# Kernel optimization log

Measured on AMD Instinct MI355X. Metric: run time of the kernel, lower is better.

Reference implementation:

```python
import jax
import jax.numpy as jnp
from jax import lax
import numpy as np

D_MODEL = 1024
BATCH = 16
SEQ = 2048
DEPTH = 2

GRID_W = 64
CTX_LEN = 256
HEAD_DIM = 64
GLA_HEADS = 4
GLA_DK = 32
GLA_DV = 64
GLA_QK = GLA_HEADS * GLA_DK
GLA_V = GLA_HEADS * GLA_DV
GLA_GATE_RANK = 16
GLA_GATE_TAU = 16.0
GLA_CHUNK = 64
GMLP_GROUPS = 4
GMLP_GDIM = 64
GMLP_WIDTH = GMLP_GROUPS * GMLP_GDIM
GMLP_CHUNK = 128
SWA_HEADS = 8
SWA_KV_HEADS = 2
SWA_REP = SWA_HEADS // SWA_KV_HEADS
SWA_Q = SWA_HEADS * HEAD_DIM
SWA_KV = SWA_KV_HEADS * HEAD_DIM
SWA_WINDOW = 128
ROPE_AXIS_DIM = HEAD_DIM // 2
ROPE_THETA = 10000.0
MIX_WIDTH = GLA_V + GMLP_WIDTH + SWA_Q
IN_SPLITS = (GLA_QK, GLA_QK, GLA_V, GLA_V, 2 * GLA_GATE_RANK, 2 * GMLP_WIDTH, SWA_Q, SWA_KV, SWA_KV)
IN_COLS = 2 * GLA_QK + 2 * GLA_V + 2 * GLA_GATE_RANK + 2 * GMLP_WIDTH + SWA_Q + 2 * SWA_KV
D_FF = -(-8 * D_MODEL // (3 * 256)) * 256


def rmsnorm(x, g, eps=1e-6):
    xf = x.astype(jnp.float32)
    y = xf * lax.rsqrt(jnp.mean(xf * xf, axis=-1, keepdims=True) + eps)
    return (y * g.astype(jnp.float32)).astype(x.dtype)


def layernorm(x, g, b, eps=1e-5):
    xf = x.astype(jnp.float32)
    mu = jnp.mean(xf, axis=-1, keepdims=True)
    xc = xf - mu
    y = xc * lax.rsqrt(jnp.mean(xc * xc, axis=-1, keepdims=True) + eps)
    return y * g.astype(jnp.float32) + b.astype(jnp.float32)


def modulate(h, shift, scale):
    return h * (1.0 + scale) + shift


def split_cols(z):
    offsets = np.cumsum(np.array(IN_SPLITS))[:-1].tolist()
    return jnp.split(z, offsets, axis=-1)


def rope_axis(x, ang):
    half = x.shape[-1] // 2
    cos = jnp.cos(ang)[:, None, :]
    sin = jnp.sin(ang)[:, None, :]
    x1, x2 = x[..., :half], x[..., half:]
    return jnp.concatenate([x1 * cos - x2 * sin, x2 * cos + x1 * sin], axis=-1)


def rope_2d(x, ang_row, ang_col):
    return jnp.concatenate([rope_axis(x[..., :ROPE_AXIS_DIM], ang_row),
                            rope_axis(x[..., ROPE_AXIS_DIM:], ang_col)], axis=-1)


def gla_heads(a, d):
    b, t = a.shape[:2]
    return a.astype(jnp.float32).reshape(b, t, GLA_HEADS, d).transpose(0, 2, 1, 3)


def gla_log_gates(code, wa2, ba):
    z = code @ wa2.astype(jnp.float32) + ba.astype(jnp.float32)
    return gla_heads(jax.nn.log_sigmoid(z) / GLA_GATE_TAU, GLA_DK)


def gla_chunk_scan(q, k, v, logg, s0):
    b, h, t, _ = q.shape
    n = t // GLA_CHUNK

    def chunks(a):
        return a.reshape(b, h, n, GLA_CHUNK, a.shape[-1]).transpose(2, 0, 1, 3, 4)

    causal = jnp.tril(jnp.ones((GLA_CHUNK, GLA_CHUNK), dtype=bool))[:, :, None]

    def step(s, inp):
        qc, kc, vc, gc = inp
        cum = jnp.cumsum(gc, axis=2)
        diff = cum[:, :, :, None, :] - cum[:, :, None, :, :]
        decay = jnp.exp(jnp.where(causal, diff, -jnp.inf))
        att = jnp.einsum('bhtd,bhsd,bhtsd->bhts', qc, kc, decay)
        o = att @ vc + jnp.einsum('bhtd,bhde->bhte', qc * jnp.exp(cum), s)
        cum_end = cum[:, :, -1:, :]
        s = jnp.exp(cum_end[:, :, 0, :])[..., None] * s + jnp.einsum(
            'bhsd,bhse->bhde', kc * jnp.exp(cum_end - cum), vc)
        return s, o

    s, o = lax.scan(step, s0, (chunks(q), chunks(k), chunks(v), chunks(logg)))
    return o.transpose(1, 2, 0, 3, 4).reshape(b, h, t, v.shape[-1]), s


def gla_mixer(zl, zc, wa2, ba, norm_g, need_ctx):
    def prep(q, k, v, code):
        cf, cb = jnp.split(code.astype(jnp.float32), 2, axis=-1)
        return (gla_heads(q, GLA_DK) * GLA_DK ** -0.5, gla_heads(k, GLA_DK), gla_heads(v, GLA_DV),
                gla_log_gates(cf, wa2[0], ba[0]), gla_log_gates(cb, wa2[1], ba[1]))

    lq, lk, lv, lgf, lgb = prep(zl[0], zl[1], zl[2], zl[4])
    cq, ck, cv, cgf, cgb = prep(zc[0], zc[1], zc[2], zc[4])
    s0 = jnp.zeros((lq.shape[0], GLA_HEADS, GLA_DK, GLA_DV), jnp.float32)
    flip = lambda a: a[:, :, ::-1]
    oc_f, s_f = gla_chunk_scan(cq, ck, cv, cgf, s0)
    oc_b, s_b = gla_chunk_scan(flip(cq), flip(ck), flip(cv), flip(cgb), s0)
    ol_f, _ = gla_chunk_scan(lq, lk, lv, lgf, s_f)
    ol_b, _ = gla_chunk_scan(flip(lq), flip(lk), flip(lv), flip(lgb), s_b)

    def finish(o, g):
        bb, _, t, _ = o.shape
        o = rmsnorm(o.transpose(0, 2, 1, 3), norm_g)
        g = g.astype(jnp.float32).reshape(bb, t, GLA_HEADS, GLA_DV)
        return (o * jax.nn.silu(g)).reshape(bb, t, GLA_V)

    y_lat = finish(ol_f + flip(ol_b), zl[3])
    y_ctx = finish(oc_f + flip(oc_b), zc[3]) if need_ctx else None
    return y_lat, y_ctx


def gmlp_mixer(z, ln_g, ln_b, ws, bs):
    zf = jax.nn.gelu(z.astype(jnp.float32), approximate=False)
    u, v = jnp.split(zf, 2, axis=-1)
    v = layernorm(v, ln_g, ln_b)
    b, t, _ = v.shape
    vb = v.reshape(b, t // GMLP_CHUNK, GMLP_CHUNK, GMLP_GROUPS, GMLP_GDIM)
    mixed = jnp.einsum('gpq,bnqgc->bnpgc', ws.astype(jnp.float32), vb) + bs.astype(jnp.float32).T[:, :, None]
    return u * mixed.reshape(b, t, GMLP_WIDTH)


def band_blocks(a):
    b, t = a.shape[:2]
    w = SWA_WINDOW
    ap = jnp.pad(a, ((0, 0), (w, w), (0, 0), (0, 0)))
    blk = ap.reshape(b, t // w + 2, w, *a.shape[2:])
    return jnp.concatenate([blk[:, :-2], blk[:, 1:-1], blk[:, 2:]], axis=2)


def swa_mixer(zl, zc, ang_row, ang_col, sink, need_ctx):
    f32 = jnp.float32
    w = SWA_WINDOW
    scale = HEAD_DIM ** -0.5
    q_l, k_l, v_l = [a.astype(f32) for a in zl]
    b, t = q_l.shape[:2]
    nb = t // w
    q_l = rope_2d(q_l.reshape(b, t, SWA_HEADS, HEAD_DIM), ang_row, ang_col) * scale
    k_l = rope_2d(k_l.reshape(b, t, SWA_KV_HEADS, HEAD_DIM), ang_row, ang_col)
    v_l = v_l.reshape(b, t, SWA_KV_HEADS, HEAD_DIM)
    n_ctx = zc[0].shape[1]
    k_c = zc[1].astype(f32).reshape(b, n_ctx, SWA_KV_HEADS, HEAD_DIM)
    v_c = zc[2].astype(f32).reshape(b, n_ctx, SWA_KV_HEADS, HEAD_DIM)
    sink = sink.astype(f32).reshape(SWA_KV_HEADS, SWA_REP)

    qb = q_l.reshape(b, nb, w, SWA_KV_HEADS, SWA_REP, HEAD_DIM)
    kb, vb = band_blocks(k_l), band_blocks(v_l)
    blk = jnp.arange(nb)[:, None, None]
    t_pos = blk * w + jnp.arange(w)[None, :, None]
    s_pos = blk * w + jnp.arange(3 * w)[None, None, :] - w
    valid = (s_pos >= 0) & (s_pos < t) & (jnp.abs(t_pos - s_pos) <= w)
    s_loc = jnp.where(valid[None, :, None, None], jnp.einsum('bnqgrd,bnkgd->bngrqk', qb, kb), -jnp.inf)
    s_ctx = jnp.einsum('bnqgrd,bkgd->bngrqk', qb, k_c)
    sink_l = sink[None, None, :, :, None, None]
    m = jnp.maximum(jnp.maximum(s_loc.max(-1, keepdims=True), s_ctx.max(-1, keepdims=True)), sink_l)
    p_loc = jnp.exp(s_loc - m)
    p_ctx = jnp.exp(s_ctx - m)
    inv = 1.0 / (p_loc.sum(-1, keepdims=True) + p_ctx.sum(-1, keepdims=True) + jnp.exp(sink_l - m))
    o = (jnp.einsum('bngrqk,bnkgd->bnqgrd', p_loc * inv, vb)
         + jnp.einsum('bngrqk,bkgd->bnqgrd', p_ctx * inv, v_c))
    y_lat = o.reshape(b, t, SWA_Q)
    if not need_ctx:
        return y_lat, None
    q_c = zc[0].astype(f32).reshape(b, n_ctx, SWA_KV_HEADS, SWA_REP, HEAD_DIM) * scale
    s = jnp.einsum('bqgrd,bkgd->bgrqk', q_c, k_c)
    sink_c = sink[None, :, :, None, None]
    mc = jnp.maximum(s.max(-1, keepdims=True), sink_c)
    p = jnp.exp(s - mc)
    p = p / (p.sum(-1, keepdims=True) + jnp.exp(sink_c - mc))
    y_ctx = jnp.einsum('bgrqk,bkgd->bqgrd', p, v_c).reshape(b, n_ctx, SWA_Q)
    return y_lat, y_ctx


def hybrid_mixer(h_lat, h_ctx, ang_row, ang_col, w_in, w_out, gla_wa2, gla_ba, gla_norm,
                 gmlp_ln_g, gmlp_ln_b, gmlp_ws, gmlp_bs, gmlp_out_g, swa_sink, swa_out_g, need_ctx):
    zl = split_cols(h_lat @ w_in)
    zc = split_cols(h_ctx @ w_in)
    a_lat, a_ctx = gla_mixer(zl[0:5], zc[0:5], gla_wa2, gla_ba, gla_norm, need_ctx)
    c_lat, c_ctx = swa_mixer(zl[6:9], zc[6:9], ang_row, ang_col, swa_sink, need_ctx)

    def merge(a_out, z_gm, c_out, dtype):
        b_out = rmsnorm(gmlp_mixer(z_gm, gmlp_ln_g, gmlp_ln_b, gmlp_ws, gmlp_bs), gmlp_out_g)
        cat = jnp.concatenate([a_out, b_out, rmsnorm(c_out, swa_out_g)], axis=-1)
        return cat.astype(dtype) @ w_out

    y_lat = merge(a_lat, zl[5], c_lat, h_lat.dtype)
    y_ctx = merge(a_ctx, zc[5], c_ctx, h_ctx.dtype) if need_ctx else None
    return y_lat, y_ctx


def swiglu(h, w_gu, w_down):
    g, u = jnp.split(h @ w_gu, 2, axis=-1)
    return (jax.nn.silu(g) * u) @ w_down


def setup_inputs(seed: int = 0) -> dict:
    key = jax.random.key(seed)
    ks = jax.random.split(key, 32)
    f32 = jnp.float32

    def nrm(k, shape, scale):
        return jax.random.normal(k, shape, f32) * scale

    def gain(k, shape):
        return 1.0 + 0.05 * jax.random.normal(k, shape, f32)

    d = D_MODEL
    return {
        'x': nrm(ks[0], (BATCH, SEQ, d), 1.0),
        'c': nrm(ks[1], (BATCH, d), 1.0),
        'ctx': nrm(ks[2], (BATCH, CTX_LEN, d), 1.0),
        'c_ctx': nrm(ks[3], (d,), 1.0),
        'mod_w': nrm(ks[4], (DEPTH, d, 6 * d), 0.5 * d ** -0.5),
        'mod_b': nrm(ks[5], (DEPTH, 6 * d), 0.01),
        'n1_pre': gain(ks[6], (DEPTH, d)),
        'n1_post': gain(ks[7], (DEPTH, d)),
        'n2_pre': gain(ks[8], (DEPTH, d)),
        'n2_post': gain(ks[9], (DEPTH, d)),
        'w_in': nrm(ks[10], (DEPTH, d, IN_COLS), d ** -0.5),
        'w_out': nrm(ks[11], (DEPTH, MIX_WIDTH, d), MIX_WIDTH ** -0.5),
        'gla_wa2': nrm(ks[12], (DEPTH, 2, GLA_GATE_RANK, GLA_QK), GLA_GATE_RANK ** -0.5),
        'gla_ba': nrm(ks[13], (DEPTH, 2, GLA_QK), 0.1),
        'gla_norm': gain(ks[14], (DEPTH, GLA_DV)),
        'gmlp_ln_g': gain(ks[15], (DEPTH, GMLP_WIDTH)),
        'gmlp_ln_b': nrm(ks[16], (DEPTH, GMLP_WIDTH), 0.02),
        'gmlp_ws': nrm(ks[17], (DEPTH, GMLP_GROUPS, GMLP_CHUNK, GMLP_CHUNK), GMLP_CHUNK ** -0.5),
        'gmlp_bs': 1.0 + nrm(ks[18], (DEPTH, GMLP_GROUPS, GMLP_CHUNK), 0.02),
        'gmlp_out_g': gain(ks[19], (DEPTH, GMLP_WIDTH)),
        'swa_sink': nrm(ks[20], (DEPTH, SWA_HEADS), 0.5),
# ... rest of the reference not shown
```

## Files before the change

kernel.hip:

```cpp
#include <hip/hip_runtime.h>
#include <hip/hip_cooperative_groups.h>
#include <cstdio>
namespace cg = cooperative_groups;

#ifndef MK_ONE_LAUNCH
#define MK_ONE_LAUNCH 1
#endif

#define DI __device__ __forceinline__
typedef unsigned short u16;
using bf16x8 = __attribute__((ext_vector_type(8))) short;
using f32x4 = __attribute__((ext_vector_type(4))) float;
#define MFMA16(a, b, c) __builtin_amdgcn_mfma_f32_16x16x32_bf16((a), (b), (c), 0, 0, 0)

constexpr int NT = 256;
constexpr int DM = 1024;
constexpr int NB = 16;
constexpr int TL = 2048;
constexpr int TC = 256;
constexpr int M_LAT = NB * TL;
constexpr int M_CTX = NB * TC;
constexpr int M_ALL = M_LAT + M_CTX;
constexpr int ZW = 2304;
constexpr int IN_COLS = 2080;
constexpr int DFF = 2816;
constexpr int ZQ = 0, ZK = 128, ZV = 256, ZOG = 512, ZGU = 768, ZGV = 1024, ZSQ = 1280, ZSK = 1792, ZSV = 1920, ZGF = 2048, ZGB = 2176;
constexpr int NSLOT = 36;
constexpr int SMEM_BYTES = 73728;

struct Params {
  const float *x, *c, *ctx, *c_ctx, *mod_w, *mod_b, *n1_pre, *n1_post, *n2_pre, *n2_post, *w_in, *w_out,
      *gla_wa2, *gla_ba, *gla_norm, *gmlp_ln_g, *gmlp_ln_b, *gmlp_ws, *gmlp_bs, *gmlp_out_g, *swa_sink, *swa_out_g,
      *ffn_w_gu, *ffn_w_down;
  float* out;
  u16 *WinT, *WoutT, *WguT, *WdT;
  float *mod, *rope;
  u16 *h, *z, *cat, *y, *act;
  float *xc, *L, *Dd;
};

DI u16 f2bf(float f) { unsigned u = __float_as_uint(f); u += 0x7fffu + ((u >> 16) & 1u); return (u16)(u >> 16); }
DI float bf2f(u16 h) { return __uint_as_float(((unsigned)h) << 16); }
DI unsigned pack2(float a, float b) { return (unsigned)f2bf(a) | ((unsigned)f2bf(b) << 16); }
DI float wave_sum(float v) {
#pragma unroll
  for (int o = 32; o >= 1; o >>= 1) v += __shfl_xor(v, o);
  return v;
}
DI float silu_f(float x) { return x / (1.f + __expf(-x)); }
DI float gelu_f(float x) { return 0.5f * x * (1.f + erff(x * 0.70710678118654752f)); }
DI float logsigmoid_f(float z) { return fminf(z, 0.f) - log1pf(__expf(-fabsf(z))); }
DI void unpack8(const uint4& v, float* f) {
  f[0] = __uint_as_float(v.x << 16); f[1] = __uint_as_float(v.x & 0xffff0000u);
  f[2] = __uint_as_float(v.y << 16); f[3] = __uint_as_float(v.y & 0xffff0000u);
  f[4] = __uint_as_float(v.z << 16); f[5] = __uint_as_float(v.z & 0xffff0000u);
  f[6] = __uint_as_float(v.w << 16); f[7] = __uint_as_float(v.w & 0xffff0000u);
}

DI int colmap_win(int n) { return n < 768 ? n : n + 32; }
DI int colmap_gu(int n) { int blk = n >> 4, w = n & 15; return (blk >> 1) * 16 + w + ((blk & 1) ? DFF : 0); }

template <int CM>
DI void transpose_tile(const float* __restrict__ src, int ld_src, int k0, int n0, u16* __restrict__ dst, int K, float* tile) {
  const int tid = threadIdx.x;
  {
    const int j = tid & 63, i0 = tid >> 6;
    const int n = n0 + j;
    const int col = CM == 1 ? colmap_win(n) : (CM == 2 ? colmap_gu(n) : n);
#pragma unroll
    for (int ii = 0; ii < 16; ++ii) {
      const int k = i0 + 4 * ii;
      tile[k * 65 + j] = src[(size_t)(k0 + k) * ld_src + col];
    }
  }
  __syncthreads();
  {
    const int kk = tid & 63, nn0 = tid >> 6;
#pragma unroll
    for (int ii = 0; ii < 16; ++ii) {
      const int n = nn0 + 4 * ii;
      dst[(size_t)(n0 + n) * K + k0 + kk] = f2bf(tile[kk * 65 + n]);
    }
  }
  __syncthreads();
}

DI void phase_prep(const Params& p, char* smem) {
  float* sf = (float*)smem;
  const int tid = threadIdx.x, lane = tid & 63, wave = tid >> 6;
  constexpr int N_TR_L = 512 + 256 + 1408 + 704;
  constexpr int N_TR = 2 * N_TR_L;
  constexpr int N_FOLD = 64, N_MOD = 192, N_ROPE = 256;
  constexpr int N_ALL = N_TR + N_FOLD + N_MOD + N_ROPE;
  for (int item = blockIdx.x; item < N_ALL; item += gridDim.x) {
    if (item < N_TR) {
      const int l = item / N_TR_L;
      int r = item - l * N_TR_L;
      if (r < 512) {
        transpose_tile<1>(p.w_in + (size_t)l * DM * IN_COLS, IN_COLS, (r >> 5) * 64, (r & 31) * 64, p.WinT + (size_t)l * ZW * DM, DM, sf);
      } else if (r < 768) {
        r -= 512;
        transpose_tile<0>(p.w_out + (size_t)l * DM * DM, DM, (r >> 4) * 64, (r & 15) * 64, p.WoutT + (size_t)l * DM * DM, DM, sf);
      } else if (r < 2176) {
        r -= 768;
        transpose_tile<2>(p.ffn_w_gu + (size_t)l * DM * 2 * DFF, 2 * DFF, (r / 88) * 64, (r % 88) * 64, p.WguT + (size_t)l * 2 * DFF * DM, DM, sf);
      } else {
        r -= 2176;
        transpose_tile<0>(p.ffn_w_down + (size_t)l * DFF * DM, DM, (r >> 4) * 64, (r & 15) * 64, p.WdT + (size_t)l * DM * DFF, DFF, sf);
      }
    } else if (item < N_TR + N_FOLD) {
      const int idx = item - N_TR;
      const int l = idx >> 5, dir = (idx >> 4) & 1, k0 = (idx & 15) * 64;
      float* wa = sf;
      float* cd = sf + 2048;
      const float* wa2 = p.gla_wa2 + (size_t)(l * 2 + dir) * 16 * 128;
      for (int i = tid; i < 2048; i += NT) wa[i] = wa2[i];
      for (int i = tid; i < 1024; i += NT) {
        const int kk = i >> 4, r = i & 15;
        cd[kk * 17 + r] = p.w_in[(size_t)l * DM * IN_COLS + (size_t)(k0 + kk) * IN_COLS + 768 + dir * 16 + r];
      }
      __syncthreads();
      const int kk = tid & 63, jg = tid >> 6;
      u16* dst = p.WinT + (size_t)l * ZW * DM;
      for (int jj = 0; jj < 32; ++jj) {
        const int j = jg * 32 + jj;
        float s = 0.f;
#pragma unroll
        for (int r = 0; r < 16; ++r) s += cd[kk * 17 + r] * wa[r * 128 + j];
        dst[(size_t)(ZGF + dir * 128 + j) * DM + k0 + kk] = f2bf(s);
      }
      __syncthreads();
    } else if (item < N_TR + N_FOLD + N_MOD) {
      const int cgi = item - N_TR - N_FOLD;
      const int gc = cgi * 64 + lane;
      const int l = gc / 6144, n = gc - l * 6144;
      for (int i = tid; i < 17 * 1024; i += NT) {
        const float v = i < 16 * 1024 ? p.c[i] : p.c_ctx[i - 16 * 1024];
        sf[i] = silu_f(v);
      }
      __syncthreads();
      float acc[17];
#pragma unroll
      for (int r = 0; r < 17; ++r) acc[r] = 0.f;
      const float* W = p.mod_w + (size_t)l * DM * 6144 + n;
      const int kb = wave * 256;
#pragma unroll 4
      for (int k = kb; k < kb + 256; ++k) {
        const float wv = W[(size_t)k * 6144];
#pragma unroll
        for (int r = 0; r < 17; ++r) acc[r] += sf[r * 1024 + k] * wv;
      }
      __syncthreads();
#pragma unroll
      for (int r = 0; r < 17; ++r) sf[(wave * 17 + r) * 64 + lane] = acc[r];
      __syncthreads();
      for (int o = tid; o < 17 * 64; o += NT) {
        const int r = o >> 6, ln = o & 63;
        const float s = sf[(0 * 17 + r) * 64 + ln] + sf[(1 * 17 + r) * 64 + ln] + sf[(2 * 17 + r) * 64 + ln] + sf[(3 * 17 + r) * 64 + ln];
        const int nn = cgi * 64 + ln - l * 6144;
        p.mod[(size_t)(l * 17 + r) * 6144 + nn] = s + p.mod_b[l * 6144 + nn];
      }
      __syncthreads();
    } else {
      const int idx = item - N_TR - N_FOLD - N_MOD;
      const int e = idx * 256 + tid;
      const int t = e >> 5, f = e & 31;
      const int fi = f & 15;
      const float inv = powf(10000.f, -(float)(2 * fi) / 32.f);
      const float pos = f < 16 ? (float)(t >> 6) : (float)(t & 63);
      const float ang = pos * inv;
      p.rope[e * 2 + 0] = cosf(ang);
      p.rope[e * 2 + 1] = sinf(ang);
    }
  }
}

DI void phase_rows(const Params& p, int mode, int Mrows, bool first_layer_input, int l_in, int gate_idx, const float* gpost,
                   bool write_h, int l_out, int sh_idx, const float* gpre) {
  const int tid = threadIdx.x, lane = tid & 63, wave = tid >> 6;
  for (int row = blockIdx.x * 4 + wave; row < Mrows; row += gridDim.x * 4) {
    const bool lat = row < M_LAT;
    const int mrow = lat ? (row >> 11) : 16;
    const float* xin;
    float* xout;
    if (lat) {
      xin = (first_layer_input ? p.x : p.out) + (size_t)row * DM;
      xout = p.out + (size_t)row * DM;
    } else {
      xin = (first_layer_input ? p.ctx : p.xc) + (size_t)(row - M_LAT) * DM;
      xout = p.xc + (size_t)(row - M_LAT) * DM;
    }
    float4 xv[4];
#pragma unroll
    for (int i = 0; i < 4; ++i) xv[i] = *(const float4*)(xin + lane * 4 + 256 * i);
    if (mode == 1) {
      const u16* yr = p.y + (size_t)row * DM;
      float4 yv[4];
      float ss = 0.f;
#pragma unroll
      for (int i = 0; i < 4; ++i) {
        const uint2 u = *(const uint2*)(yr + lane * 4 + 256 * i);
        yv[i].x = __uint_as_float(u.x << 16); yv[i].y = __uint_as_float(u.x & 0xffff0000u);
        yv[i].z = __uint_as_float(u.y << 16); yv[i].w = __uint_as_float(u.y & 0xffff0000u);
        ss += yv[i].x * yv[i].x + yv[i].y * yv[i].y + yv[i].z * yv[i].z + yv[i].w * yv[i].w;
      }
      ss = wave_sum(ss);
      const float rstd = rsqrtf(ss * (1.f / DM) + 1e-6f);
      const float* gate = p.mod + (size_t)(l_in * 17 + mrow) * 6144 + gate_idx * 1024;
#pragma unroll
      for (int i = 0; i < 4; ++i) {
        const int c0 = lane * 4 + 256 * i;
        const float4 g = *(const float4*)(gpost + c0);
        const float4 gt = *(const float4*)(gate + c0);
        xv[i].x += gt.x * (yv[i].x * rstd * g.x);
        xv[i].y += gt.y * (yv[i].y * rstd * g.y);
        xv[i].z += gt.z * (yv[i].z * rstd * g.z);
        xv[i].w += gt.w * (yv[i].w * rstd * g.w);
        *(float4*)(xout + c0) = xv[i];
      }
    }
    if (write_h) {
      float ss = 0.f;
#pragma unroll
      for (int i = 0; i < 4; ++i) ss += xv[i].x * xv[i].x + xv[i].y * xv[i].y + xv[i].z * xv[i].z + xv[i].w * xv[i].w;
      ss = wave_sum(ss);
      const float rstd = rsqrtf(ss * (1.f / DM) + 1e-6f);
      const float* sh = p.mod + (size_t)(l_out * 17 + mrow) * 6144 + sh_idx * 1024;
      const float* sc = sh + 1024;
      u16* hr = p.h + (size_t)row * DM;
#pragma unroll
      for (int i = 0; i < 4; ++i) {
        const int c0 = lane * 4 + 256 * i;
        const float4 g = *(const float4*)(gpre + c0);
        const float4 a = *(const float4*)(sh + c0);
        const float4 s = *(const float4*)(sc + c0);
        uint2 o;
        o.x = pack2(xv[i].x * rstd * g.x * (1.f + s.x) + a.x, xv[i].y * rstd * g.y * (1.f + s.y) + a.y);
        o.y = pack2(xv[i].z * rstd * g.z * (1.f + s.z) + a.z, xv[i].w * rstd * g.w * (1.f + s.w) + a.w);
        *(uint2*)(hr + c0) = o;
      }
    }
  }
}

template <int EPI>
DI void phase_gemm(const u16* __restrict__ A, const u16* __restrict__ Bt, int M, int N, int K, u16* __restrict__ C, int ldc, char* smem) {
  const int tid = threadIdx.x, lane = tid & 63, wave = tid >> 6;
  const int wm = wave >> 1, wn = wave & 1;
  const int l15 = lane & 15, lq = lane >> 4;
  constexpr int LDS_ROW = 72;
  u16* sA = (u16*)smem;
  u16* sB = sA + 2 * 128 * LDS_ROW;
  const int tiles_n = N >> 7;
  const int ntiles = (M >> 7) * tiles_n;
  const int nk = K >> 6;
  for (int tile = blockIdx.x; tile < ntiles; tile += gridDim.x) {
    const int tm = tile / tiles_n, tn = tile - tm * tiles_n;
    const u16* Ag = A + (size_t)(tm * 128) * K;
    const u16* Bg = Bt + (size_t)(tn * 128) * K;
    uint4 ra[4], rb[4];
#pragma unroll
    for (int i = 0; i < 4; ++i) {
      const int c = tid + 256 * i, r = c >> 3, kc = c & 7;
      ra[i] = *(const uint4*)(Ag + (size_t)r * K + kc * 8);
      rb[i] = *(const uint4*)(Bg + (size_t)r * K + kc * 8);
    }
#pragma unroll
    for (int i = 0; i < 4; ++i) {
      const int c = tid + 256 * i, r = c >> 3, kc = c & 7;
      *(uint4*)(sA + r * LDS_ROW + kc * 8) = ra[i];
      *(uint4*)(sB + r * LDS_ROW + kc * 8) = rb[i];
    }
    __syncthreads();
    f32x4 acc[4][4];
#pragma unroll
    for (int i = 0; i < 4; ++i)
#pragma unroll
      for (int j = 0; j < 4; ++j) acc[i][j] = f32x4{0.f, 0.f, 0.f, 0.f};
    for (int kt = 0; kt < nk; ++kt) {
      const bool more = kt + 1 < nk;
      if (more) {
        const int ko = (kt + 1) * 64;
#pragma unroll
        for (int i = 0; i < 4; ++i) {
          const int c = tid + 256 * i, r = c >> 3, kc = c & 7;
          ra[i] = *(const uint4*)(Ag + (size_t)r * K + ko + kc * 8);
          rb[i] = *(const uint4*)(Bg + (size_t)r * K + ko + kc * 8);
        }
      }
      const u16* a_s = sA + (kt & 1) * 128 * LDS_ROW + (wm * 64 + l15) * LDS_ROW + lq * 8;
      const u16* b_s = sB + (kt & 1) * 128 * LDS_ROW + (wn * 64 + l15) * LDS_ROW + lq * 8;
#pragma unroll
      for (int ks = 0; ks < 2; ++ks) {
        bf16x8 af[4], bfr[4];
#pragma unroll
        for (int i = 0; i < 4; ++i) af[i] = *(const bf16x8*)(a_s + i * 16 * LDS_ROW + ks * 32);
#pragma unroll
        for (int j = 0; j < 4; ++j) bfr[j] = *(const bf16x8*)(b_s + j * 16 * LDS_ROW + ks * 32);
#pragma unroll
        for (int i = 0; i < 4; ++i)
#pragma unroll
          for (int j = 0; j < 4; ++j) acc[i][j] = MFMA16(af[i], bfr[j], acc[i][j]);
      }
      if (more) {
        u16* dA = sA + ((kt + 1) & 1) * 128 * LDS_ROW;
        u16* dB = sB + ((kt + 1) & 1) * 128 * LDS_ROW;
#pragma unroll
        for (int i = 0; i < 4; ++i) {
          const int c = tid + 256 * i, r = c >> 3, kc = c & 7;
          *(uint4*)(dA + r * LDS_ROW + kc * 8) = ra[i];
          *(uint4*)(dB + r * LDS_ROW + kc * 8) = rb[i];
        }
      }
      __syncthreads();
    }
    const int row0 = tm * 128 + wm * 64 + lq * 4;
    if (EPI == 0) {
      const int col0 = tn * 128 + wn * 64 + l15;
#pragma unroll
      for (int i = 0; i < 4; ++i)
#pragma unroll
        for (int j = 0; j < 4; ++j)
#pragma unroll
          for (int r = 0; r < 4; ++r)
            C[(size_t)(row0 + i * 16 + r) * ldc + col0 + j * 16] = f2bf(acc[i][j][r]);
    } else {
      const int col0 = tn * 64 + wn * 32 + l15;
#pragma unroll
      for (int i = 0; i < 4; ++i)
#pragma unroll
        for (int jj = 0; jj < 2; ++jj)
#pragma unroll
          for (int r = 0; r < 4; ++r) {
            const float g = acc[i][2 * jj][r], u = acc[i][2 * jj + 1][r];
            C[(size_t)(row0 + i * 16 + r) * ldc + col0 + jj * 16] = f2bf(silu_f(g) * u);
          }
    }
  }
}

DI void swa_item(const Params& p, int layer, int item, bool ctxq, char* smem) {
  const int tid = threadIdx.x, lane = tid & 63, wave = tid >> 6;
  const int l15 = lane & 15, lq = lane >> 4;
  u16* Ks = (u16*)smem;
  u16* Vt = Ks + 128 * 72;
  u16* Ps = Vt + 64 * 136;
  u16* Pw = Ps + wave * 32 * 136;
  const int hq = item & 7;
  const int g = hq >> 2;
  int b, n;
  if (!ctxq) { n = (item >> 3) & 15; b = item >> 7; } else { n = (item >> 3) & 1; b = item >> 4; }
  const int qrow0 = (ctxq ? (M_LAT + b * TC + n * 128) : (b * TL + n * 128)) + wave * 32;
  const int ctxrow0 = M_LAT + b * TC;
  bf16x8 Q[2][2];
#pragma unroll
  for (int rt = 0; rt < 2; ++rt)
#pragma unroll
    for (int ks = 0; ks < 2; ++ks) {
      const int row = qrow0 + rt * 16 + l15;
      const int sub = lq * 8;
      const u16* zr = p.z + (size_t)row * ZW + ZSQ + hq * 64 + ks * 32;
      float own[8], par[8], o[8];
      unpack8(*(const uint4*)(zr + sub), own);
      if (!ctxq) {
        unpack8(*(const uint4*)(zr + (sub ^ 16)), par);
        const int t = n * 128 + wave * 32 + rt * 16 + l15;
        const float* rp = p.rope + ((size_t)t * 32 + ks * 16 + (sub & 8)) * 2;
#pragma unroll
        for (int e = 0; e < 8; ++e) {
          const float cs = rp[e * 2], sn = rp[e * 2 + 1];
          o[e] = (sub < 16) ? (own[e] * cs - par[e] * sn) : (own[e] * cs + par[e] * sn);
        }
      } else {
#pragma unroll
        for (int e = 0; e < 8; ++e) o[e] = own[e];
      }
      uint4 pk;
      pk.x = pack2(o[0] * 0.125f, o[1] * 0.125f); pk.y = pack2(o[2] * 0.125f, o[3] * 0.125f);
      pk.z = pack2(o[4] * 0.125f, o[5] * 0.125f); pk.w = pack2(o[6] * 0.125f, o[7] * 0.125f);
      Q[rt][ks] = __builtin_bit_cast(bf16x8, pk);
    }
  const float sink = p.swa_sink[layer * 8 + hq];
  float mrun[2][4], lrun[2][4];
  f32x4 O[2][4];
#pragma unroll
  for (int rt = 0; rt < 2; ++rt) {
#pragma unroll
    for (int j = 0; j < 4; ++j) { mrun[rt][j] = sink; lrun[rt][j] = 1.f; }
#pragma unroll
    for (int dt = 0; dt < 4; ++dt) O[rt][dt] = f32x4{0.f, 0.f, 0.f, 0.f};
  }
  for (int kt = (ctxq ? 3 : 0); kt < 5; ++kt) {
    int krow0; bool latk = kt < 3; int nk = 0;
    if (latk) {
      nk = n + kt - 1;
      if (nk < 0 || nk > 15) continue;
      krow0 = b * TL + nk * 128;
    } else {
      krow0 = ctxrow0 + (kt - 3) * 128;
    }
    __syncthreads();
#pragma unroll 1
    for (int i = 0; i < 4; ++i) {
      const int c = tid + 256 * i, j = c >> 3, ch = c & 7;
      const u16* zr = p.z + (size_t)(krow0 + j) * ZW;
      {
        const uint4 ownv = *(const uint4*)(zr + ZSK + g * 64 + ch * 8);
        uint4 outv = ownv;
        if (latk) {
          float own[8], par[8], o[8];
          unpack8(ownv, own);
          unpack8(*(const uint4*)(zr + ZSK + g * 64 + (ch ^ 2) * 8), par);
          const int t = nk * 128 + j;
          const float* rp = p.rope + ((size_t)t * 32 + (ch >> 2) * 16 + (ch & 1) * 8) * 2;
#pragma unroll
          for (int e = 0; e < 8; ++e) {
            const float cs = rp[e * 2], sn = rp[e * 2 + 1];
            o[e] = ((ch & 2) == 0) ? (own[e] * cs - par[e] * sn) : (own[e] * cs + par[e] * sn);
          }
          outv.x = pack2(o[0], o[1]); outv.y = pack2(o[2], o[3]); outv.z = pack2(o[4], o[5]); outv.w = pack2(o[6], o[7]);
        }
        *(uint4*)(Ks + j * 72 + ch * 8) = outv;
      }
      {
        const uint4 vv = *(const uint4*)(zr + ZSV + g * 64 + ch * 8);
        u16* vt = Vt + (ch * 8) * 136 + j;
        vt[0 * 136] = (u16)(vv.x & 0xffff); vt[1 * 136] = (u16)(vv.x >> 16);
        vt[2 * 136] = (u16)(vv.y & 0xffff); vt[3 * 136] = (u16)(vv.y >> 16);
        vt[4 * 136] = (u16)(vv.z & 0xffff); vt[5 * 136] = (u16)(vv.z >> 16);
        vt[6 * 136] = (u16)(vv.w & 0xffff); vt[7 * 136] = (u16)(vv.w >> 16);
      }
    }
    __syncthreads();
    f32x4 S[2][8];
#pragma unroll
    for (int ct = 0; ct < 8; ++ct) {
      const bf16x8 k0 = *(const bf16x8*)(Ks + (ct * 16 + l15) * 72 + lq * 8);
      const bf16x8 k1 = *(const bf16x8*)(Ks + (ct * 16 + l15) * 72 + 32 + lq * 8);
#pragma unroll
      for (int rt = 0; rt < 2; ++rt) {
        f32x4 s = f32x4{0.f, 0.f, 0.f, 0.f};
        s = MFMA16(Q[rt][0], k0, s);
        s = MFMA16(Q[rt][1], k1, s);
        S[rt][ct] = s;
      }
    }
    if (kt == 0 || kt == 2) {
#pragma unroll
      for (int rt = 0; rt < 2; ++rt)
#pragma unroll
        for (int ct = 0; ct < 8; ++ct)
#pragma unroll
          for (int j = 0; j < 4; ++j) {
            const int qi = wave * 32 + rt * 16 + lq * 4 + j;
            const int kj = ct * 16 + l15;
            const bool valid = (kt == 0) ? (kj >= qi) : (kj <= qi);
            if (!valid) S[rt][ct][j] = -1e30f;
          }
    }
#pragma unroll
    for (int rt = 0; rt < 2; ++rt)
#pragma unroll
      for (int j = 0; j < 4; ++j) {
        float mx = S[rt][0][j];
#pragma unroll
        for (int ct = 1; ct < 8; ++ct) mx = fmaxf(mx, S[rt][ct][j]);
        mx = fmaxf(mx, __shfl_xor(mx, 1)); mx = fmaxf(mx, __shfl_xor(mx, 2));
        mx = fmaxf(mx, __shfl_xor(mx, 4)); mx = fmaxf(mx, __shfl_xor(mx, 8));
        const float mnew = fmaxf(mrun[rt][j], mx);
        const float alpha = __expf(mrun[rt][j] - mnew);
        mrun[rt][j] = mnew;
        float rs = 0.f;
#pragma unroll
        for (int ct = 0; ct < 8; ++ct) {
          const float pv = __expf(S[rt][ct][j] - mnew);
          S[rt][ct][j] = pv;
          rs += pv;
        }
        rs += __shfl_xor(rs, 1); rs += __shfl_xor(rs, 2); rs += __shfl_xor(rs, 4); rs += __shfl_xor(rs, 8);
        lrun[rt][j] = lrun[rt][j] * alpha + rs;
#pragma unroll
        for (int dt = 0; dt < 4; ++dt) O[rt][dt][j] *= alpha;
#pragma unroll
        for (int ct = 0; ct < 8; ++ct) Pw[(rt * 16 + lq * 4 + j) * 136 + ct * 16 + l15] = f2bf(S[rt][ct][j]);
      }
    __syncthreads();
#pragma unroll
    for (int kk = 0; kk < 4; ++kk) {
      bf16x8 pf[2], vf[4];
#pragma unroll
      for (int rt = 0; rt < 2; ++rt) pf[rt] = *(const bf16x8*)(Pw + (rt * 16 + l15) * 136 + kk * 32 + lq * 8);
#pragma unroll
      for (int dt = 0; dt < 4; ++dt) vf[dt] = *(const bf16x8*)(Vt + (dt * 16 + l15) * 136 + kk * 32 + lq * 8);
#pragma unroll
      for (int rt = 0; rt < 2; ++rt)
#pragma unroll
        for (int dt = 0; dt < 4; ++dt) O[rt][dt] = MFMA16(pf[rt], vf[dt], O[rt][dt]);
    }
  }
#pragma unroll
  for (int rt = 0; rt < 2; ++rt)
#pragma unroll
    for (int j = 0; j < 4; ++j) {
      const float inv = 1.f / lrun[rt][j];
      const int row = qrow0 + rt * 16 + lq * 4 + j;
#pragma unroll
      for (int dt = 0; dt < 4; ++dt) p.cat[(size_t)row * DM + 512 + hq * 64 + dt * 16 + l15] = f2bf(O[rt][dt][j] * inv);
    }
  __syncthreads();
}

DI void gmlp_item(const Params& p, int layer, int ci, char* smem) {
  const int tid = threadIdx.x, lane = tid & 63, wave = tid >> 6;
  const int l15 = lane & 15, lq = lane >> 4;
  u16* vT = (u16*)smem;
  float* rowss = (float*)(smem + 256 * 136 * 2);
  const int grow0 = ci * 128;
  const float* lng = p.gmlp_ln_g + layer * 256;
  const float* lnb = p.gmlp_ln_b + layer * 256;
  for (int i = 0; i < 32; ++i) {
    const int pr = wave * 32 + i;
    const u16* zr = p.z + (size_t)(grow0 + pr) * ZW + ZGV + lane * 4;
    const uint2 u = *(const uint2*)zr;
    float v[4];
    v[0] = gelu_f(__uint_as_float(u.x << 16)); v[1] = gelu_f(__uint_as_float(u.x & 0xffff0000u));
    v[2] = gelu_f(__uint_as_float(u.y << 16)); v[3] = gelu_f(__uint_as_float(u.y & 0xffff0000u));
    const float mean = wave_sum(v[0] + v[1] + v[2] + v[3]) * (1.f / 256.f);
    float q = 0.f;
#pragma unroll
    for (int e = 0; e < 4; ++e) { v[e] -= mean; q += v[e] * v[e]; }
    q = wave_sum(q) * (1.f / 256.f);
    const float rstd = rsqrtf(q + 1e-5f);
#pragma unroll
    for (int e = 0; e < 4; ++e) {
      const int c = lane * 4 + e;
      vT[c * 136 + pr] = f2bf(v[e] * rstd * lng[c] + lnb[c]);
    }
  }
  __syncthreads();
  const int g = wave;
  const float* ws = p.gmlp_ws + (size_t)(layer * 4 + g) * 128 * 128;
  const float* bs = p.gmlp_bs + (size_t)(layer * 4 + g) * 128;
  const float* og = p.gmlp_out_g + layer * 256;
  for (int half = 0; half < 2; ++half) {
    f32x4 acc[4][4];
#pragma unroll
    for (int rt = 0; rt < 4; ++rt)
#pragma unroll
      for (int ct = 0; ct < 4; ++ct) acc[rt][ct] = f32x4{0.f, 0.f, 0.f, 0.f};
#pragma unroll 1
    for (int ks = 0; ks < 4; ++ks) {
      bf16x8 vf[4];
#pragma unroll
      for (int ct = 0; ct < 4; ++ct) vf[ct] = *(const bf16x8*)(vT + (g * 64 + ct * 16 + l15) * 136 + ks * 32 + lq * 8);
#pragma unroll
      for (int rt = 0; rt < 4; ++rt) {
        const float* wr = ws + (size_t)(half * 64 + rt * 16 + l15) * 128 + ks * 32 + lq * 8;
        const float4 w0 = *(const float4*)wr, w1 = *(const float4*)(wr + 4);
        uint4 pk;
        pk.x = pack2(w0.x, w0.y); pk.y = pack2(w0.z, w0.w); pk.z = pack2(w1.x, w1.y); pk.w = pack2(w1.z, w1.w);
        const bf16x8 af = __builtin_bit_cast(bf16x8, pk);
#pragma unroll
        for (int ct = 0; ct < 4; ++ct) acc[rt][ct] = MFMA16(af, vf[ct], acc[rt][ct]);
      }
    }
#pragma unroll
    for (int rt = 0; rt < 4; ++rt)
#pragma unroll
      for (int j = 0; j < 4; ++j) {
        const int pr = half * 64 + rt * 16 + lq * 4 + j;
        const float bias = bs[pr];
        const u16* zr = p.z + (size_t)(grow0 + pr) * ZW + ZGU + g * 64 + l15;
        float ss = 0.f;
#pragma unroll
        for (int ct = 0; ct < 4; ++ct) {
          const float u = gelu_f(bf2f(zr[ct * 16]));
          const float val = u * (acc[rt][ct][j] + bias);
          acc[rt][ct][j] = val;
          ss += val * val;
        }
        ss += __shfl_xor(ss, 1); ss += __shfl_xor(ss, 2); ss += __shfl_xor(ss, 4); ss += __shfl_xor(ss, 8);
        if (l15 == 0) rowss[g * 128 + pr] = ss;
      }
    __syncthreads();
#pragma unroll
    for (int rt = 0; rt < 4; ++rt)
#pragma unroll
      for (int j = 0; j < 4; ++j) {
        const int pr = half * 64 + rt * 16 + lq * 4 + j;
        const float tot = rowss[pr] + rowss[128 + pr] + rowss[256 + pr] + rowss[384 + pr];
        const float rstd = rsqrtf(tot * (1.f / 256.f) + 1e-6f);
#pragma unroll
        for (int ct = 0; ct < 4; ++ct) {
          const int c = g * 64 + ct * 16 + l15;
          p.cat[(size_t)(grow0 + pr) * DM + 256 + c] = f2bf(acc[rt][ct][j] * rstd * og[c]);
        }
      }
  }
  __syncthreads();
}

DI int gla_row(int b, int c, int s) { return c < 4 ? (M_LAT + b * TC + c * 64 + s) : (b * TL + (c - 4) * 64 + s); }
DI int gla_slot(int c, int dir) { return dir == 0 ? c : (c < 4 ? 3 - c : 39 - c); }

DI void gla_cum(const Params& p, int layer, int b, int h, int c, int dir, float* cum) {
  const int tid = threadIdx.x, lane = tid & 63, wave = tid >> 6;
  {
    const int s = tid >> 2, d0 = (tid & 3) * 8;
    const u16* zr = p.z + (size_t)gla_row(b, c, s) * ZW + (dir ? ZGB : ZGF) + h * 32 + d0;
    float zf[8];
    unpack8(*(const uint4*)zr, zf);
    const float* ba = p.gla_ba + (size_t)(layer * 2 + dir) * 128 + h * 32 + d0;
#pragma unroll
    for (int e = 0; e < 8; ++e) cum[s * 32 + d0 + e] = logsigmoid_f(zf[e] + ba[e]) * (1.f / 16.f);
  }
  __syncthreads();
  {
    const int s = dir ? 63 - lane : lane;
#pragma unroll
    for (int dd = 0; dd < 8; ++dd) {
      const int d = wave * 8 + dd;
      float v = cum[s * 32 + d];
#pragma unroll
      for (int off = 1; off < 64; off <<= 1) {
        const float t = __shfl_up(v, off);
        if (lane >= off) v += t;
      }
      cum[s * 32 + d] = v;
    }
  }
  __syncthreads();
}

DI void gla_a_item(const Params& p, int layer, int item, char* smem) {
  const int tid = threadIdx.x;
  float* cum = (float*)smem;
  float* kt = cum + 2048;
  float* vs = kt + 2112;
  const int c = item % NSLOT, h = (item / NSLOT) & 3, b = item / (NSLOT * 4);
  for (int i = tid; i < 512; i += NT) {
    const int s = i >> 3, ch = i & 7;
    float f[8];
    unpack8(*(const uint4*)(p.z + (size_t)gla_row(b, c, s) * ZW + ZV + h * 64 + ch * 8), f);
#pragma unroll
    for (int e = 0; e < 8; ++e) vs[s * 64 + ch * 8 + e] = f[e];
  }
  for (int dir = 0; dir < 2; ++dir) {
    gla_cum(p, layer, b, h, c, dir, cum);
    const int send = dir ? 0 : 63;
    {
      const int s = tid >> 2, d0 = (tid & 3) * 8;
      float kf[8];
      unpack8(*(const uint4*)(p.z + (size_t)gla_row(b, c, s) * ZW + ZK + h * 32 + d0), kf);
#pragma unroll
      for (int e = 0; e < 8; ++e) kt[s * 33 + d0 + e] = kf[e] * __expf(cum[send * 32 + d0 + e] - cum[s * 32 + d0 + e]);
    }
    const size_t sidx = ((size_t)((b * 4 + h) * 2 + dir) * NSLOT + gla_slot(c, dir));
    if (tid < 32) p.Dd[sidx * 32 + tid] = __expf(cum[send * 32 + tid]);
    __syncthreads();
    {
      const int d = tid >> 3, e0 = (tid & 7) * 8;
      float acc[8];
#pragma unroll
      for (int e = 0; e < 8; ++e) acc[e] = 0.f;
      for (int s = 0; s < 64; ++s) {
        const float a = kt[s * 33 + d];
        const float4 v0 = *(const float4*)(vs + s * 64 + e0), v1 = *(const float4*)(vs + s * 64 + e0 + 4);
        acc[0] += a * v0.x; acc[1] += a * v0.y; acc[2] += a * v0.z; acc[3] += a * v0.w;
        acc[4] += a * v1.x; acc[5] += a * v1.y; acc[6] += a * v1.z; acc[7] += a * v1.w;
      }
      float* Lp = p.L + sidx * 2048 + d * 64 + e0;
      *(float4*)Lp = make_float4(acc[0], acc[1], acc[2], acc[3]);
      *(float4*)(Lp + 4) = make_float4(acc[4], acc[5], acc[6], acc[7]);
    }
    __syncthreads();
  }
}

DI void phase_gla_b(const Params& p) {
  const int total = NB * 4 * 2 * 2048;
  for (int idx = blockIdx.x * NT + threadIdx.x; idx < total; idx += gridDim.x * NT) {
    const int chain = idx >> 11, de = idx & 2047, d = de >> 6;
    float S = 0.f;
    float* Lp = p.L + (size_t)chain * NSLOT * 2048 + de;
    const float* Dp = p.Dd + (size_t)chain * NSLOT * 32 + d;
    for (int sl = 0; sl < NSLOT; ++sl) {
      const float loc = Lp[(size_t)sl * 2048];
      Lp[(size_t)sl * 2048] = S;
      S = Dp[sl * 32] * S + loc;
    }
  }
}

DI void gla_c_item(const Params& p, int layer, int item, char* smem) {
  const int tid = threadIdx.x;
  float* cum = (float*)smem;
  float* qt = cum + 2048;
  float* kt = qt + 2112;
  float* vs = kt + 2112;
  float* att = vs + 4096;
  float* Ss = att + 4160;
  const int c = item % NSLOT, h = (item / NSLOT) & 3, b = item / (NSLOT * 4);
  for (int i = tid; i < 512; i += NT) {
    const int s = i >> 3, ch = i & 7;
    float f[8];
    unpack8(*(const uint4*)(p.z + (size_t)gla_row(b, c, s) * ZW + ZV + h * 64 + ch * 8), f);
#pragma unroll
    for (int e = 0; e < 8; ++e) vs[s * 64 + ch * 8 + e] = f[e];
  }
  const int t = tid >> 2, sg = tid & 3, e0 = sg * 16;
  float o[16];
#pragma unroll
  for (int e = 0; e < 16; ++e) o[e] = 0.f;
  for (int dir = 0; dir < 2; ++dir) {
    gla_cum(p, layer, b, h, c, dir, cum);
    {
      const int s = tid >> 2, d0 = (tid & 3) * 8;
      const u16* zr = p.z + (size_t)gla_row(b, c, s) * ZW + h * 32 + d0;
      float qf[8], kf[8];
      unpack8(*(const uint4*)(zr + ZQ), qf);
      unpack8(*(const uint4*)(zr + ZK), kf);
#pragma unroll
      for (int e = 0; e < 8; ++e) {
        const float cv = cum[s * 32 + d0 + e];
        qt[s * 33 + d0 + e] = qf[e] * 0.17677669529663687f * __expf(cv);
        kt[s * 33 + d0 + e] = kf[e] * __expf(-cv);
      }
      const size_t sidx = ((size_t)((b * 4 + h) * 2 + dir) * NSLOT + gla_slot(c, dir));
      const float* Lp = p.L + sidx * 2048;
      *(float4*)(Ss + tid * 8) = *(const float4*)(Lp + tid * 8);
      *(float4*)(Ss + tid * 8 + 4) = *(const float4*)(Lp + tid * 8 + 4);
    }
    __syncthreads();
    {
      float qr[32];
#pragma unroll
      for (int d = 0; d < 32; ++d) qr[d] = qt[t * 33 + d];
#pragma unroll 1
      for (int i = 0; i < 16; ++i) {
        const int s = sg * 16 + i;
        float a = 0.f;
#pragma unroll
        for (int d = 0; d < 32; ++d) a += qr[d] * kt[s * 33 + d];
        const bool valid = dir ? (s >= t) : (s <= t);
        a = valid ? a : 0.f;
        if (dir == 0) att[t * 65 + s] = a; else att[t * 65 + s] += a;
      }
#pragma unroll 2
      for (int d = 0; d < 32; ++d) {
        const float a = qr[d];
        const float* sp = Ss + d * 64 + e0;
#pragma unroll
        for (int e = 0; e < 16; e += 4) {
          const float4 v = *(const float4*)(sp + e);
          o[e] += a * v.x; o[e + 1] += a * v.y; o[e + 2] += a * v.z; o[e + 3] += a * v.w;
        }
      }
    }
    __syncthreads();
  }
#pragma unroll 2
  for (int s = 0; s < 64; ++s) {
    const float a = att[t * 65 + s];
    const float* vp = vs + s * 64 + e0;
#pragma unroll
    for (int e = 0; e < 16; e += 4) {
      const float4 v = *(const float4*)(vp + e);
      o[e] += a * v.x; o[e + 1] += a * v.y; o[e + 2] += a * v.z; o[e + 3] += a * v.w;
    }
  }
  float ss = 0.f;
#pragma unroll
  for (int e = 0; e < 16; ++e) ss += o[e] * o[e];
  ss += __shfl_xor(ss, 1); ss += __shfl_xor(ss, 2);
  const float rstd = rsqrtf(ss * (1.f / 64.f) + 1e-6f);
  const int row = gla_row(b, c, t);
  const u16* ogp = p.z + (size_t)row * ZW + ZOG + h * 64 + e0;
  float og[16];
  unpack8(*(const uint4*)ogp, og);
  unpack8(*(const uint4*)(ogp + 8), og + 8);
  const float* gn = p.gla_norm + layer * 64 + e0;
  unsigned pk[8];
#pragma unroll
  for (int e = 0; e < 16; e += 2)
    pk[e >> 1] = pack2(o[e] * rstd * gn[e] * silu_f(og[e]), o[e + 1] * rstd * gn[e + 1] * silu_f(og[e + 1]));
  u16* cp = p.cat + (size_t)row * DM + h * 64 + e0;
  *(uint4*)cp = make_uint4(pk[0], pk[1], pk[2], pk[3]);
  *(uint4*)(cp + 8) = make_uint4(pk[4], pk[5], pk[6], pk[7]);
  __syncthreads();
}

DI void swa_norm_rows(const Params& p, int layer, int Mrows) {
  const int tid = threadIdx.x, lane = tid & 63, wave = tid >> 6;
  const float* g = p.swa_out_g + layer * 512 + lane * 8;
  for (int row = blockIdx.x * 4 + wave; row < Mrows; row += gridDim.x * 4) {
    u16* cp = p.cat + (size_t)row * DM + 512 + lane * 8;
    float f[8];
    unpack8(*(const uint4*)cp, f);
    float ss = 0.f;
#pragma unroll
    for (int e = 0; e < 8; ++e) ss += f[e] * f[e];
    ss = wave_sum(ss);
    const float rstd = rsqrtf(ss * (1.f / 512.f) + 1e-6f);
    uint4 o;
    o.x = pack2(f[0] * rstd * g[0], f[1] * rstd * g[1]); o.y = pack2(f[2] * rstd * g[2], f[3] * rstd * g[3]);
    o.z = pack2(f[4] * rstd * g[4], f[5] * rstd * g[5]); o.w = pack2(f[6] * rstd * g[6], f[7] * rstd * g[7]);
    *(uint4*)cp = o;
  }
}

DI void phase_mix_a(const Params& p, int layer, char* smem) {
  const bool need_ctx = layer == 0;
  const int n_swa = 2048, n_swac = need_ctx ? 256 : 0, n_gm = need_ctx ? 288 : 256, n_gla = NB * 4 * NSLOT;
  const int total = n_swa + n_swac + n_gm + n_gla;
  for (int item = blockIdx.x; item < total; item += gridDim.x) {
    int it = item;
    if (it < n_swa) { swa_item(p, layer, it, false, smem); continue; }
    it -= n_swa;
    if (it < n_swac) { swa_item(p, layer, it, true, smem); continue; }
    it -= n_swac;
    if (it < n_gm) { gmlp_item(p, layer, it, smem); continue; }
    it -= n_gm;
    gla_a_item(p, layer, it, smem);
  }
}

DI void phase_mix_c(const Params& p, int layer, char* smem) {
  const bool need_ctx = layer == 0;
  const int n_gla = NB * 4 * NSLOT;
  for (int item = blockIdx.x; item < n_gla; item += gridDim.x) {
    const int c = item % NSLOT;
    if (!need_ctx && c < 4) continue;
    gla_c_item(p, layer, item, smem);
  }
  swa_norm_rows(p, layer, need_ctx ? M_ALL : M_LAT);
}

constexpr int N_STEPS = 2 + 2 * 9;

DI void run_step(const Params& p, int step, char* smem) {
  if (step == 0) { phase_prep(p, smem); return; }
  if (step == 1) { phase_rows(p, 0, M_ALL, true, 0, 0, nullptr, true, 0, 0, p.n1_pre); return; }
  const int l = (step - 2) / 9, ph = (step - 2) % 9;
  const int Mo = l == 0 ? M_ALL : M_LAT;
  switch (ph) {
    case 0: phase_gemm<0>(p.h, p.WinT + (size_t)l * ZW * DM, M_ALL, ZW, DM, p.z, ZW, smem); break;
    case 1: phase_mix_a(p, l, smem); break;
    case 2: phase_gla_b(p); break;
    case 3: phase_mix_c(p, l, smem); break;
    case 4: phase_gemm<0>(p.cat, p.WoutT + (size_t)l * DM * DM, Mo, DM, DM, p.y, DM, smem); break;
    case 5: phase_rows(p, 1, Mo, l == 0, l, 2, p.n1_post + l * DM, true, l, 3, p.n2_pre + l * DM); break;
    case 6: phase_gemm<1>(p.h, p.WguT + (size_t)l * 2 * DFF * DM, Mo, 2 * DFF, DM, p.act, DFF, smem); break;
    case 7: phase_gemm<0>(p.act, p.WdT + (size_t)l * DM * DFF, Mo, DM, DFF, p.y, DM, smem); break;
    case 8: phase_rows(p, 1, Mo, false, l, 5, p.n2_post + l * DM, l == 0, l + 1, 0, p.n1_pre + (l + 1 < 2 ? l + 1 : 1) * DM); break;
  }
}

template <int S>
DI void run_one(const Params& p, int step_begin, int step_end, char* smem) {
  if (step_begin <= S && S < step_end) {
    run_step(p, S, smem);
    if (S + 1 < step_end) cg::this_grid().sync();
  }
}

__global__ void __launch_bounds__(NT, 2) fwd_kernel(Params p_unused, int step_begin, int step_end) {
  __shared__ __attribute__((aligned(16))) char smem[SMEM_BYTES];
  const Params& p = *(const Params*)__builtin_amdgcn_kernarg_segment_ptr();
  run_one<0>(p, step_begin, step_end, smem);  run_one<1>(p, step_begin, step_end, smem);
  run_one<2>(p, step_begin, step_end, smem);  run_one<3>(p, step_begin, step_end, smem);
  run_one<4>(p, step_begin, step_end, smem);  run_one<5>(p, step_begin, step_end, smem);
  run_one<6>(p, step_begin, step_end, smem);  run_one<7>(p, step_begin, step_end, smem);
  run_one<8>(p, step_begin, step_end, smem);  run_one<9>(p, step_begin, step_end, smem);
  run_one<10>(p, step_begin, step_end, smem); run_one<11>(p, step_begin, step_end, smem);
  run_one<12>(p, step_begin, step_end, smem); run_one<13>(p, step_begin, step_end, smem);
  run_one<14>(p, step_begin, step_end, smem); run_one<15>(p, step_begin, step_end, smem);
  run_one<16>(p, step_begin, step_end, smem); run_one<17>(p, step_begin, step_end, smem);
  run_one<18>(p, step_begin, step_end, smem); run_one<19>(p, step_begin, step_end, smem);
}

extern "C" void kernel_launch(void* const* d_in, const int* in_sizes, int n_in, void* d_out, int out_size, void* d_ws,
                              size_t ws_size, hipStream_t stream) {
  static int grid_blocks = 0;
  if (!grid_blocks) {
    int dev = 0, cus = 0, per_cu = 0;
    hipGetDevice(&dev);
    hipDeviceGetAttribute(&cus, hipDeviceAttributeMultiprocessorCount, dev);
    hipOccupancyMaxActiveBlocksPerMultiprocessor(&per_cu, fwd_kernel, NT, 0);
    if (per_cu < 1) per_cu = 1;
    if (per_cu > 2) per_cu = 2;
    grid_blocks = cus * per_cu;
  }
  Params p{};
  const float** fp = (const float**)&p;
  for (int i = 0; i < 24; ++i) fp[i] = (const float*)d_in[i];
  p.out = (float*)d_out;
  char* w = (char*)d_ws;
  size_t off = 0;
  auto take = [&](size_t bytes) { char* r = w + off; off += (bytes + 255) & ~(size_t)255; return r; };
  p.WinT = (u16*)take((size_t)2 * ZW * DM * 2);
  p.WoutT = (u16*)take((size_t)2 * DM * DM * 2);
  p.WguT = (u16*)take((size_t)2 * 2 * DFF * DM * 2);
  p.WdT = (u16*)take((size_t)2 * DM * DFF * 2);
  p.mod = (float*)take((size_t)2 * 17 * 6144 * 4);
  p.rope = (float*)take((size_t)TL * 32 * 2 * 4);
  p.h = (u16*)take((size_t)M_ALL * DM * 2);
  p.z = (u16*)take((size_t)M_ALL * ZW * 2);
  p.cat = (u16*)take((size_t)M_ALL * DM * 2);
  p.act = p.z;
  p.y = (u16*)take((size_t)M_ALL * DM * 2);
  p.xc = (float*)take((size_t)M_CTX * DM * 4);
  p.L = (float*)take((size_t)NB * 4 * 2 * NSLOT * 2048 * 4);
  p.Dd = (float*)take((size_t)NB * 4 * 2 * NSLOT * 32 * 4);
  if (off > ws_size) { fprintf(stderr, "workspace too small: need %zu have %zu\n", off, ws_size); return; }
#if MK_ONE_LAUNCH
  int sb = 0, se = N_STEPS;
  void* args[] = {&p, &sb, &se};
  hipError_t e = hipLaunchCooperativeKernel((void*)fwd_kernel, dim3(grid_blocks), dim3(NT), args, 0, stream);
  if (e != hipSuccess) fprintf(stderr, "cooperative launch failed: %s (grid %d)\n", hipGetErrorString(e), grid_blocks);
#else
  for (int s = 0; s < N_STEPS; ++s) fwd_kernel<<<grid_blocks, NT, 0, stream>>>(p, s, s + 1);
#endif
}
```

Measured before the change: 5.390 ms.

## Replace cooperative-groups grid sync with hierarchical per-XCD atomic barrier

Adds a two-level grid barrier: blocks first count arrivals within their own XCD (read from a hardware register), and the last arriver of each XCD then joins a top-level counter across XCDs. This replaces cg::this_grid().sync() between the 19 phase boundaries, so that most atomic traffic stays within an XCD and less cross-die contention happens at each sync. It adds a memset of the barrier words before launch, spin loops with a timeout escape, and correctness risk if the memory fences or the per-XCD counts are wrong.

```diff
diff --git a/kernel.hip b/kernel.hip
--- a/kernel.hip
+++ b/kernel.hip
@@ -37,6 +37,7 @@
   float *mod, *rope;
   u16 *h, *z, *cat, *y, *act;
   float *xc, *L, *Dd;
+  unsigned* bar;
 };
 
 DI u16 f2bf(float f) { unsigned u = __float_as_uint(f); u += 0x7fffu + ((u >> 16) & 1u); return (u16)(u >> 16); }
@@ -836,6 +837,69 @@
   swa_norm_rows(p, layer, need_ctx ? M_ALL : M_LAT);
 }
 
+
+#define XB_TMO      128
+#define XB_XCNT(j)  (256  + 64 * (j))
+#define XB_XSUB(j)  (1280 + 64 * (j))
+#define XB_XGEN(j)  (2304 + 64 * (j))
+#define XB_TOP      3328
+#define XB_TOPGEN   3392
+#define XCD_BAR_WORDS 3456
+#define XB_SPIN_CAP (1u << 22)
+#define LAS __attribute__((address_space(3)))
+DI unsigned xb_ld(unsigned* p) { return __hip_atomic_load(p, __ATOMIC_RELAXED, __HIP_MEMORY_SCOPE_AGENT); }
+DI unsigned xb_add(unsigned* p, unsigned v) { return __hip_atomic_fetch_add(p, v, __ATOMIC_RELAXED, __HIP_MEMORY_SCOPE_AGENT); }
+DI unsigned xb_xcc_id() { return (unsigned)__builtin_amdgcn_s_getreg((3 << 11) | 20) & 0xFu; }
+#define XB_SPIN(cond, bar) do { unsigned _sp = 0; while (cond) { __builtin_amdgcn_s_sleep(1); \
+    if ((++_sp & 255u) == 0u) { if (xb_ld(&(bar)[XB_TMO])) break; if (_sp > XB_SPIN_CAP) { atomicAdd(&(bar)[XB_TMO], 1u); break; } } } } while (0)
+struct XcdBarrier { unsigned* bar; unsigned x; volatile LAS unsigned* st; };
+DI XcdBarrier xcd_barrier_post(unsigned* bar, volatile LAS unsigned* st) {
+  XcdBarrier b; b.bar = bar; b.x = xb_xcc_id(); b.st = st;
+  if (threadIdx.x == 0) (void)xb_add(&bar[XB_XCNT(b.x)], 1u);
+  return b;
+}
+DI void xcd_barrier_complete(unsigned* bar, unsigned x, unsigned& nloc, unsigned& nx) {
+  const unsigned G = gridDim.x * gridDim.y * gridDim.z;
+  unsigned sum, cnt, mine, sp = 0u;
+  for (;;) {
+    sum = 0u; cnt = 0u; mine = 0u;
+#pragma unroll
+    for (unsigned j = 0; j < 16; ++j) { const unsigned c = xb_ld(&bar[XB_XCNT(j)]); sum += c; cnt += (c > 0u) ? 1u : 0u; mine = (j == x) ? c : mine; }
+    if (sum == G) break;
+    __builtin_amdgcn_s_sleep(1);
+    if ((++sp & 255u) == 0u) { if (xb_ld(&bar[XB_TMO])) break; if (sp > XB_SPIN_CAP) { atomicAdd(&bar[XB_TMO], 1u); break; } }
+  }
+  nloc = mine > 0u ? mine : 1u; nx = cnt > 0u ? cnt : 1u;
+}
+DI void xcd_barrier(const XcdBarrier& b) {
+  asm volatile("s_waitcnt vmcnt(0)" ::: "memory");
+  __syncthreads();
+  if (threadIdx.x == 0) {
+    unsigned* bar = b.bar;
+    __builtin_amdgcn_s_waitcnt(0);
+    unsigned nloc = b.st[0], nx = b.st[1];
+    if (nloc == 0u) { xcd_barrier_complete(bar, b.x, nloc, nx); b.st[0] = nloc; b.st[1] = nx; }
+    const unsigned old = xb_add(&bar[XB_XSUB(b.x)], 1u);
+    const unsigned gen = old / nloc;
+    if (old + 1u == (gen + 1u) * nloc) {
+      __builtin_amdgcn_fence(__ATOMIC_RELEASE, "agent");
+      asm volatile("s_waitcnt vmcnt(0)" ::: "memory");
+      const unsigned og = xb_add(&bar[XB_TOP], 1u);
+      const unsigned tg = og / nx;
+      if (og + 1u == (tg + 1u) * nx) xb_add(&bar[XB_TOPGEN], 1u);
+      else XB_SPIN(xb_ld(&bar[XB_TOPGEN]) == tg, bar);
+      __builtin_amdgcn_fence(__ATOMIC_ACQUIRE, "agent");
+      xb_add(&bar[XB_XGEN(b.x)], 1u);
+      asm volatile("s_waitcnt vmcnt(0)" ::: "memory");
+    } else {
+      XB_SPIN(xb_ld(&bar[XB_XGEN(b.x)]) == gen, bar);
+      __builtin_amdgcn_fence(__ATOMIC_ACQUIRE, "agent");
+      asm volatile("s_waitcnt vmcnt(0)" ::: "memory");
+    }
+  }
+  __syncthreads();
+}
+
 constexpr int N_STEPS = 2 + 2 * 9;
 
 DI void run_step(const Params& p, int step, char* smem) {
@@ -857,26 +921,33 @@
 }
 
 template <int S>
-DI void run_one(const Params& p, int step_begin, int step_end, char* smem) {
+DI void run_one(const Params& p, int step_begin, int step_end, int use_cg, const XcdBarrier& xb, char* smem) {
   if (step_begin <= S && S < step_end) {
     run_step(p, S, smem);
-    if (S + 1 < step_end) cg::this_grid().sync();
-  }
-}
-
-__global__ void __launch_bounds__(NT, 2) fwd_kernel(Params p_unused, int step_begin, int step_end) {
+    if (S + 1 < step_end) {
+      if (use_cg) cg::this_grid().sync();
+      else xcd_barrier(xb);
+    }
+  }
+}
+
+__global__ void __launch_bounds__(NT, 2) fwd_kernel(Params p_unused, int step_begin, int step_end, int use_cg) {
   __shared__ __attribute__((aligned(16))) char smem[SMEM_BYTES];
+  __shared__ uint4 xb_words;
   const Params& p = *(const Params*)__builtin_amdgcn_kernarg_segment_ptr();
-  run_one<0>(p, step_begin, step_end, smem);  run_one<1>(p, step_begin, step_end, smem);
-  run_one<2>(p, step_begin, step_end, smem);  run_one<3>(p, step_begin, step_end, smem);
-  run_one<4>(p, step_begin, step_end, smem);  run_one<5>(p, step_begin, step_end, smem);
-  run_one<6>(p, step_begin, step_end, smem);  run_one<7>(p, step_begin, step_end, smem);
-  run_one<8>(p, step_begin, step_end, smem);  run_one<9>(p, step_begin, step_end, smem);
-  run_one<10>(p, step_begin, step_end, smem); run_one<11>(p, step_begin, step_end, smem);
-  run_one<12>(p, step_begin, step_end, smem); run_one<13>(p, step_begin, step_end, smem);
-  run_one<14>(p, step_begin, step_end, smem); run_one<15>(p, step_begin, step_end, smem);
-  run_one<16>(p, step_begin, step_end, smem); run_one<17>(p, step_begin, step_end, smem);
-  run_one<18>(p, step_begin, step_end, smem); run_one<19>(p, step_begin, step_end, smem);
+  if (threadIdx.x == 0) xb_words = make_uint4(0u, 0u, 0u, 0u);
+  __syncthreads();
+  XcdBarrier xb = xcd_barrier_post(p.bar, (volatile LAS unsigned*)&xb_words);
+  run_one<0>(p, step_begin, step_end, use_cg, xb, smem);  run_one<1>(p, step_begin, step_end, use_cg, xb, smem);
+  run_one<2>(p, step_begin, step_end, use_cg, xb, smem);  run_one<3>(p, step_begin, step_end, use_cg, xb, smem);
+  run_one<4>(p, step_begin, step_end, use_cg, xb, smem);  run_one<5>(p, step_begin, step_end, use_cg, xb, smem);
+  run_one<6>(p, step_begin, step_end, use_cg, xb, smem);  run_one<7>(p, step_begin, step_end, use_cg, xb, smem);
+  run_one<8>(p, step_begin, step_end, use_cg, xb, smem);  run_one<9>(p, step_begin, step_end, use_cg, xb, smem);
+  run_one<10>(p, step_begin, step_end, use_cg, xb, smem); run_one<11>(p, step_begin, step_end, use_cg, xb, smem);
+  run_one<12>(p, step_begin, step_end, use_cg, xb, smem); run_one<13>(p, step_begin, step_end, use_cg, xb, smem);
+  run_one<14>(p, step_begin, step_end, use_cg, xb, smem); run_one<15>(p, step_begin, step_end, use_cg, xb, smem);
+  run_one<16>(p, step_begin, step_end, use_cg, xb, smem); run_one<17>(p, step_begin, step_end, use_cg, xb, smem);
+  run_one<18>(p, step_begin, step_end, use_cg, xb, smem); run_one<19>(p, step_begin, step_end, use_cg, xb, smem);
 }
 
 extern "C" void kernel_launch(void* const* d_in, const int* in_sizes, int n_in, void* d_out, int out_size, void* d_ws,
@@ -912,13 +983,15 @@
   p.xc = (float*)take((size_t)M_CTX * DM * 4);
   p.L = (float*)take((size_t)NB * 4 * 2 * NSLOT * 2048 * 4);
   p.Dd = (float*)take((size_t)NB * 4 * 2 * NSLOT * 32 * 4);
+  p.bar = (unsigned*)take((size_t)XCD_BAR_WORDS * 4);
   if (off > ws_size) { fprintf(stderr, "workspace too small: need %zu have %zu\n", off, ws_size); return; }
 #if MK_ONE_LAUNCH
-  int sb = 0, se = N_STEPS;
-  void* args[] = {&p, &sb, &se};
+  int sb = 0, se = N_STEPS, use_cg = 0;
+  void* args[] = {&p, &sb, &se, &use_cg};
+  (void)hipMemsetAsync(p.bar, 0, (size_t)XCD_BAR_WORDS * 4, stream);
   hipError_t e = hipLaunchCooperativeKernel((void*)fwd_kernel, dim3(grid_blocks), dim3(NT), args, 0, stream);
   if (e != hipSuccess) fprintf(stderr, "cooperative launch failed: %s (grid %d)\n", hipGetErrorString(e), grid_blocks);
 #else
-  for (int s = 0; s < N_STEPS; ++s) fwd_kernel<<<grid_blocks, NT, 0, stream>>>(p, s, s + 1);
+  for (int s = 0; s < N_STEPS; ++s) fwd_kernel<<<grid_blocks, NT, 0, stream>>>(p, s, s + 1, 0);
 #endif
 }
```

Measured after the change: 4.450 ms. 1.21x faster.
